# Kernel optimization log

Hardware: AMD Instinct MI355X
Metric: run time of the kernel (lower is better)

## Reference

```python
"""Hybrid bidirectional encoder layer (parallel head groups: multi-scale pooling mixer + multi-head latent attention), dense SwiGLU FFN and gated per-layer input embeddings.

Inputs:  x_prompt (BATCH, SEQ, D_MODEL), x_sample (DEC_BATCH, DEC_SEQ, D_MODEL),
         p_prompt (DEPTH, BATCH, SEQ, PLE_DIM), p_sample (DEPTH, DEC_BATCH, DEC_SEQ, PLE_DIM),
         followed by the per-layer parameters (stacked along a leading DEPTH axis).
Outputs: (y_prompt (BATCH, SEQ, D_MODEL), y_sample (DEC_BATCH, DEC_SEQ, D_MODEL)).
"""
import math
import jax, jax.numpy as jnp
from jax import lax

D_MODEL = 1024
BATCH = 16
SEQ = 2048
DEPTH = 1
DEC_BATCH = 8
DEC_SEQ = 2048

MIX_W = D_MODEL
POOL_W = MIX_W // 2
POOL_WINDOWS = (2, 4, 8, 16)
N_POOL_GROUPS = len(POOL_WINDOWS)
POOL_GC = POOL_W // N_POOL_GROUPS
N_HEADS = 8
QK_NOPE = 64
QK_ROPE = 32
QK_DIM = QK_NOPE + QK_ROPE
V_DIM = 64
Q_LORA = 384
KV_LORA = 256
ROPE_BASE = 10000.0
Q_BLOCK = 128
ATTN_SCALE = 1.0 / math.sqrt(QK_DIM)
IN_W = POOL_W + Q_LORA + KV_LORA + QK_ROPE
D_FF = int(math.ceil(D_MODEL * 8 / 3 / 256) * 256)
PLE_DIM = 256
EPS = 1e-6


def rms_norm(x, g):
    xf = x.astype(jnp.float32)
    y = xf * lax.rsqrt(jnp.mean(xf * xf, axis=-1, keepdims=True) + EPS)
    return (y * g.astype(jnp.float32)).astype(x.dtype)


def rope_tables(S, dtype):
    inv = ROPE_BASE ** (-jnp.arange(0, QK_ROPE, 2, dtype=jnp.float32) / QK_ROPE)
    ang = jnp.arange(S, dtype=jnp.float32)[:, None] * inv[None, :]
    return jnp.cos(ang).astype(dtype), jnp.sin(ang).astype(dtype)


def apply_rope(x, cos, sin):
    x1, x2 = jnp.split(x, 2, axis=-1)
    c = cos[None, :, None, :]
    s = sin[None, :, None, :]
    return jnp.concatenate([x1 * c - x2 * s, x1 * s + x2 * c], axis=-1)


def multiscale_pool(u, w_pool, pool_scale):
    B, S, _ = u.shape
    ug = u.reshape(B, S, N_POOL_GROUPS, POOL_GC)
    csum = jnp.cumsum(ug.astype(jnp.float32), axis=1)
    cs = jnp.concatenate([jnp.zeros_like(csum[:, :1]), csum], axis=1)
    t = jnp.arange(S)
    means = []
    for g, w in enumerate(POOL_WINDOWS):
        lo = jnp.clip(t - w // 2, 0, S)
        hi = jnp.clip(t - w // 2 + w, 0, S)
        csg = cs[:, :, g]
        cnt = (hi - lo).astype(jnp.float32)[None, :, None]
        means.append((csg[:, hi] - csg[:, lo]) / cnt)
    mean = jnp.stack(means, axis=2).astype(u.dtype)
    y = jnp.einsum('bsgc,gcd->bsgd', mean - ug, w_pool)
    return y.reshape(B, S, POOL_W) * pool_scale


def block_attention(q, k, v):
    B, S, H, D = q.shape
    nb = S // Q_BLOCK
    qb = q.reshape(B, nb, Q_BLOCK, H, D).transpose(1, 0, 2, 3, 4)

    def one(qblk):
        s = jnp.einsum('bqhd,bkhd->bhqk', qblk, k).astype(jnp.float32) * ATTN_SCALE
        p = jax.nn.softmax(s, axis=-1).astype(v.dtype)
        return jnp.einsum('bhqk,bkhd->bqhd', p, v)

    o = lax.map(one, qb)
    return o.transpose(1, 0, 2, 3, 4).reshape(B, S, H * V_DIM)


def encoder_layer(h, p, cos, sin, ln1, w_in, w_pool, pool_scale, q_a_norm, w_qb, kv_a_norm, w_kvb,
                  q_norm, k_norm, w_o, ln2, w_gate, w_up, w_down, ple_norm, w_ple_gate, w_ple_proj):
    B, S, _ = h.shape
    u = rms_norm(h, ln1)
    z = u @ w_in
    pool_in = z[..., :POOL_W]
    c_q = z[..., POOL_W:POOL_W + Q_LORA]
    c_kv = z[..., POOL_W + Q_LORA:POOL_W + Q_LORA + KV_LORA]
    k_r = z[..., POOL_W + Q_LORA + KV_LORA:]

    y_pool = multiscale_pool(pool_in, w_pool, pool_scale)

    q = (rms_norm(c_q, q_a_norm) @ w_qb).reshape(B, S, N_HEADS, QK_DIM)
    kv = (rms_norm(c_kv, kv_a_norm) @ w_kvb).reshape(B, S, N_HEADS, QK_NOPE + V_DIM)
    k_nope, v = kv[..., :QK_NOPE], kv[..., QK_NOPE:]
    k = jnp.concatenate([k_nope, jnp.broadcast_to(k_r[:, :, None, :], (B, S, N_HEADS, QK_ROPE))], axis=-1)
    q = rms_norm(q, q_norm)
    k = rms_norm(k, k_norm)
    q = jnp.concatenate([q[..., :QK_NOPE], apply_rope(q[..., QK_NOPE:], cos, sin)], axis=-1)
    k = jnp.concatenate([k[..., :QK_NOPE], apply_rope(k[..., QK_NOPE:], cos, sin)], axis=-1)
    y_att = block_attention(q, k, v)

    h = h + jnp.concatenate([y_pool, y_att], axis=-1) @ w_o

    u2 = rms_norm(h, ln2)
    h = h + (jax.nn.silu(u2 @ w_gate) * (u2 @ w_up)) @ w_down

    gate = jax.nn.sigmoid(rms_norm(h, ple_norm) @ w_ple_gate)
    return h + gate * (p @ w_ple_proj)


def setup_inputs(seed: int = 0) -> dict:
    key = jax.random.key(seed)
    ks = jax.random.split(key, 24)
    f = jnp.float32

    def nrm(k, shape, fan_in):
        return jax.random.normal(k, shape, f) * (fan_in ** -0.5)

    def gain(k, shape):
        return 1.0 + 0.1 * jax.random.normal(k, shape, f)

    L = DEPTH
    return {
        "x_prompt": jax.random.normal(ks[0], (BATCH, SEQ, D_MODEL), f),
        "x_sample": jax.random.normal(ks[1], (DEC_BATCH, DEC_SEQ, D_MODEL), f),
        "p_prompt": jax.random.normal(ks[2], (DEPTH, BATCH, SEQ, PLE_DIM), f),
        "p_sample": jax.random.normal(ks[3], (DEPTH, DEC_BATCH, DEC_SEQ, PLE_DIM), f),
        "ln1": gain(ks[4], (L, D_MODEL)),
        "w_in": nrm(ks[5], (L, D_MODEL, IN_W), D_MODEL),
        "w_pool": nrm(ks[6], (L, N_POOL_GROUPS, POOL_GC, POOL_GC), POOL_GC),
        "pool_scale": gain(ks[7], (L, POOL_W)),
        "q_a_norm": gain(ks[8], (L, Q_LORA)),
        "w_qb": nrm(ks[9], (L, Q_LORA, N_HEADS * QK_DIM), Q_LORA),
        "kv_a_norm": gain(ks[10], (L, KV_LORA)),
        "w_kvb": nrm(ks[11], (L, KV_LORA, N_HEADS * (QK_NOPE + V_DIM)), KV_LORA),
        "q_norm": gain(ks[12], (L, QK_DIM)),
        "k_norm": gain(ks[13], (L, QK_DIM)),
        "w_o": nrm(ks[14], (L, MIX_W, D_MODEL), MIX_W),
        "ln2": gain(ks[15], (L, D_MODEL)),
        "w_gate": nrm(ks[16], (L, D_MODEL, D_FF), D_MODEL),
        "w_up": nrm(ks[17], (L, D_MODEL, D_FF), D_MODEL),
        "w_down": nrm(ks[18], (L, D_FF, D_MODEL), D_FF),
        "ple_norm": gain(ks[19], (L, D_MODEL)),
        "w_ple_gate": nrm(ks[20], (L, D_MODEL, D_MODEL), D_MODEL),
        "w_ple_proj": nrm(ks[21], (L, PLE_DIM, D_MODEL), PLE_DIM),
    }


def reference(x_prompt, x_sample, p_prompt, p_sample, ln1, w_in, w_pool, pool_scale, q_a_norm, w_qb,
              kv_a_norm, w_kvb, q_norm, k_norm, w_o, ln2, w_gate, w_up, w_down, ple_norm, w_ple_gate,
              w_ple_proj):
    def run(x, p):
        cos, sin = rope_tables(x.shape[1], x.dtype)
        h = x
        for i in range(DEPTH):
            h = encoder_layer(h, p[i], cos, sin, ln1[i], w_in[i], w_pool[i], pool_scale[i], q_a_norm[i],
                              w_qb[i], kv_a_norm[i], w_kvb[i], q_norm[i], k_norm[i], w_o[i], ln2[i],
                              w_gate[i], w_up[i], w_down[i], ple_norm[i], w_ple_gate[i], w_ple_proj[i])
        return h

    y_prompt = run(x_prompt, p_prompt)
    y_sample = run(x_sample, p_sample)
    return (y_prompt, y_sample)
```

## Files before the change

kernel.hip:

```cpp
#include <hip/hip_runtime.h>
#include <cstdio>
#include <cstdint>

namespace pg8 {
#define PG8_LAS __attribute__((address_space(3)))
typedef unsigned short bf16_t;
typedef short bf16x8 __attribute__((ext_vector_type(8)));
typedef float f32x4 __attribute__((ext_vector_type(4)));
typedef unsigned u32x4 __attribute__((ext_vector_type(4)));
constexpr int BM = 256, BK = 64, HALF = 128, HTB = HALF * BK * 2  , STAGE_BYTES = 8 * HTB, NXCD = 8, WGM = 8;

__host__ __device__ __forceinline__ int lds_byte(int r, int c) { const int st = (r >> 4) * 2 + (c >> 5), rr = r & 15, cc = c & 31, ob = rr * 64 + cc * 2; return st * 1024 + (ob ^ (((ob >> 9) & 1) << 5)); }
__host__ __device__ __forceinline__ void stage_rc(int b, int& R, int& C) { const int st = b / 1024, sb = b % 1024, swz = sb ^ (((sb >> 9) & 1) << 5); R = (st >> 1) * 16 + swz / 64; C = (st & 1) * 32 + (swz % 64) / 2; }
__host__ __device__ __forceinline__ int perm32(int rho) { const int n = rho >> 4, i = rho & 15; return 8 * (i >> 2) + 4 * n + (i & 3); }

struct Unit { int pm, pn; };
struct Gemm { const bf16_t* A; const bf16_t* Bt; int M, N, K, lda; };

struct StaticOrder {
    int nM, nN, nwg, G, c;
    __host__ __device__ void init(int M, int N, int G_, int c_) { nM = M / BM; nN = N / BM; nwg = nM * nN; G = G_; c = c_; }
    __host__ __device__ bool next(int i, Unit& u) const {
        const long L = (long)i * G + c; if (L >= nwg) return false;
        int wgid = (int)L; { const int q = nwg / NXCD, r = nwg % NXCD, xcd = wgid % NXCD, off = wgid / NXCD; wgid = (xcd < r ? xcd * (q + 1) : r * (q + 1) + (xcd - r) * q) + off; }
// ... 9 lines not shown

constexpr int MROWS = 49152, SEQ = 2048, MPROMPT = 32768;
constexpr float NEPS = 1e-6f;
__device__ __forceinline__ u32x4 pack8(const f32x4 a, const f32x4 b) { u32x4 w; w.x = cvt_pk_bf16(a[0], a[1]); w.y = cvt_pk_bf16(a[2], a[3]); w.z = cvt_pk_bf16(b[0], b[1]); w.w = cvt_pk_bf16(b[2], b[3]); return w; }
__device__ __forceinline__ float sq8(const f32x4 a, const f32x4 b) { return (a[0] * a[0] + a[1] * a[1]) + (a[2] * a[2] + a[3] * a[3]) + (b[0] * b[0] + b[1] * b[1]) + (b[2] * b[2] + b[3] * b[3]); }
__device__ __forceinline__ float red_fq(float s) { s += __shfl_xor(s, 16); s += __shfl_xor(s, 32); return s; }
__device__ __forceinline__ float bflo(unsigned w) { return __uint_as_float(w << 16); }
__device__ __forceinline__ float bfhi(unsigned w) { return __uint_as_float(w & 0xffff0000u); }
#define EPI_ROWS_BEGIN _Pragma("unroll") for (int ai = 0; ai < 2; ++ai) _Pragma("unroll") for (int m = 0; m < 4; ++m) { int row = u.pm * BM + ai * HALF + wr * 64 + m * 16 + fr; asm volatile("" : "+v"(row) :: "memory");
#define EPI_ROWS_END }

struct EpiIn {
    static constexpr bool PERM = true, AFTER_DRAIN = false;
    bf16_t* z; const float* ss1; float* ss_q; float* ss_kv; float* ss_kr; float* krr; const float* kn_g; const float* tab;
    __device__ __forceinline__ void operator()(const f32x4 (&acc)[2][2][4][2], const Unit& u, int wr, int wc, int fr, int fq) const {
        const int colt = u.pn * BM + wc * 32 + 8 * fq;
        EPI_ROWS_BEGIN
            const float rs = 1.0f / sqrtf(ss1[row] * (1.0f / 1024.0f) + NEPS);
            f32x4 v00 = acc[ai][0][m][0] * rs, v01 = acc[ai][0][m][1] * rs, v10 = acc[ai][1][m][0] * rs, v11 = acc[ai][1][m][1] * rs;
            bf16_t* zr = z + (size_t)row * 1280 + colt;
            if (u.pn != 3) {
                *(u32x4*)(zr) = pack8(v00, v01); *(u32x4*)(zr + HALF) = pack8(v10, v11);
                if (u.pn == 2 || u.pn == 4) { const float s = red_fq(sq8(v00, v01) + sq8(v10, v11)); if (fq == 0) atomicAdd((u.pn == 2 ? ss_q : ss_kv) + row, s); }
            } else {
                *(u32x4*)(zr) = pack8(v00, v01);
                { const float s = red_fq(sq8(v00, v01)); if (fq == 0) atomicAdd(ss_q + row, s); }
                if (wc == 0) {
                    const float s = red_fq(sq8(v10, v11)); if (fq == 0) ss_kr[row] = s;
                    const int t = row & (SEQ - 1); const float* tb = tab + ((size_t)t * 16 + 4 * fq) * 2;
                    const f32x4 cs0 = *(const f32x4*)(tb), cs1 = *(const f32x4*)(tb + 4);
                    const f32x4 g1 = *(const f32x4*)(kn_g + 64 + 4 * fq), g2 = *(const f32x4*)(kn_g + 80 + 4 * fq);
                    f32x4 o0, o1;
                    { const float a = v10[0] * g1[0], b = v10[1] * g2[0]; o0[0] = a * cs0[0] - b * cs0[1]; o0[1] = a * cs0[1] + b * cs0[0]; }
                    { const float a = v10[2] * g1[1], b = v10[3] * g2[1]; o0[2] = a * cs0[2] - b * cs0[3]; o0[3] = a * cs0[3] + b * cs0[2]; }
                    { const float a = v11[0] * g1[2], b = v11[1] * g2[2]; o1[0] = a * cs1[0] - b * cs1[1]; o1[1] = a * cs1[1] + b * cs1[0]; }
                    { const float a = v11[2] * g1[3], b = v11[3] * g2[3]; o1[2] = a * cs1[2] - b * cs1[3]; o1[3] = a * cs1[3] + b * cs1[2]; }
                    float* kr = krr + (size_t)row * 32 + 8 * fq; *(f32x4*)kr = o0; *(f32x4*)(kr + 4) = o1;
                }
            }
        EPI_ROWS_END
    }
};
struct EpiQ {
    static constexpr bool PERM = true, AFTER_DRAIN = false;
    bf16_t* Q; const float* ss_q; float* hss;
    __device__ __forceinline__ void operator()(const f32x4 (&acc)[2][2][4][2], const Unit& u, int wr, int wc, int fr, int fq) const {
        const int s0 = u.pn * 8 + wc, s1 = s0 + 4; const int h0 = s0 / 3, p0 = s0 - 3 * h0, h1 = s1 / 3, p1 = s1 - 3 * h1;
        EPI_ROWS_BEGIN
            const float rs = 1.0f / sqrtf(ss_q[row] * (1.0f / 384.0f) + NEPS);
            const int b = row >> 11, t = row & (SEQ - 1);
            const f32x4 v00 = acc[ai][0][m][0] * rs, v01 = acc[ai][0][m][1] * rs, v10 = acc[ai][1][m][0] * rs, v11 = acc[ai][1][m][1] * rs;
            *(u32x4*)(Q + ((size_t)(b * 8 + h0) * SEQ + t) * 96 + p0 * 32 + 8 * fq) = pack8(v00, v01);
            *(u32x4*)(Q + ((size_t)(b * 8 + h1) * SEQ + t) * 96 + p1 * 32 + 8 * fq) = pack8(v10, v11);
            const float q0 = red_fq(sq8(v00, v01)), q1 = red_fq(sq8(v10, v11));
            if (fq == 0) { atomicAdd(hss + (size_t)h0 * MROWS + row, q0); atomicAdd(hss + (size_t)h1 * MROWS + row, q1); }
        EPI_ROWS_END
    }
};
struct EpiKV {
    static constexpr bool PERM = true, AFTER_DRAIN = false;
    bf16_t* K; bf16_t* V; const float* ss_kv; const float* ss_kr; const float* krr; const float* kn_g;
    __device__ __forceinline__ void operator()(const f32x4 (&acc)[2][2][4][2], const Unit& u, int wr, int wc, int fr, int fq) const {
        const int h = 2 * u.pn + (wc & 1);
        EPI_ROWS_BEGIN
            const float rs = 1.0f / sqrtf(ss_kv[row] * (1.0f / 256.0f) + NEPS);
            const int b = row >> 11, t = row & (SEQ - 1);
            f32x4 v00 = acc[ai][0][m][0] * rs, v01 = acc[ai][0][m][1] * rs, v10 = acc[ai][1][m][0] * rs, v11 = acc[ai][1][m][1] * rs;
            if (wc >= 2) {
                bf16_t* vp = V + ((size_t)(b * 8 + h) * SEQ + t) * 64 + 8 * fq;
                *(u32x4*)(vp) = pack8(v00, v01); *(u32x4*)(vp + 32) = pack8(v10, v11);
            } else {
                const float tot = red_fq(sq8(v00, v01) + sq8(v10, v11));
                const float sk = 1.0f / sqrtf((tot + ss_kr[row]) * (1.0f / 96.0f) + NEPS);
                const f32x4 g00 = *(const f32x4*)(kn_g + 8 * fq), g01 = *(const f32x4*)(kn_g + 8 * fq + 4), g10 = *(const f32x4*)(kn_g + 32 + 8 * fq), g11 = *(const f32x4*)(kn_g + 36 + 8 * fq);
                v00 = v00 * g00 * sk; v01 = v01 * g01 * sk; v10 = v10 * g10 * sk; v11 = v11 * g11 * sk;
                bf16_t* kp = K + ((size_t)(b * 8 + h) * SEQ + t) * 96 + 8 * fq;
                *(u32x4*)(kp) = pack8(v00, v01); *(u32x4*)(kp + 32) = pack8(v10, v11);
                const float* kr = krr + (size_t)row * 32 + 8 * fq; const f32x4 r0 = *(const f32x4*)kr * sk, r1 = *(const f32x4*)(kr + 4) * sk;
                *(u32x4*)(kp + 64) = pack8(r0, r1);
            }
        EPI_ROWS_END
    }
};
struct EpiRes {
    static constexpr bool PERM = true, AFTER_DRAIN = false;
    const float* xa; const float* xb; float* out; bf16_t* hb; float* ss;
    __device__ __forceinline__ void operator()(const f32x4 (&acc)[2][2][4][2], const Unit& u, int wr, int wc, int fr, int fq) const {
        const int colt = u.pn * BM + wc * 32 + 8 * fq;
        EPI_ROWS_BEGIN
            const float* br = (row < MPROMPT ? xa + (size_t)row * 1024 : xb + (size_t)(row - MPROMPT) * 1024) + colt;
            float s = 0.f;
#pragma unroll
            for (int bj = 0; bj < 2; ++bj) {
                const f32x4 h0 = *(const f32x4*)(br + bj * HALF) + acc[ai][bj][m][0], h1 = *(const f32x4*)(br + bj * HALF + 4) + acc[ai][bj][m][1];
                float* o = out + (size_t)row * 1024 + colt + bj * HALF; *(f32x4*)o = h0; *(f32x4*)(o + 4) = h1;
                *(u32x4*)(hb + (size_t)row * 1024 + colt + bj * HALF) = pack8(h0, h1);
                s += sq8(h0, h1);
            }
            s = red_fq(s); if (fq == 0) atomicAdd(ss + row, s);
        EPI_ROWS_END
    }
};
struct EpiSwiglu {
    static constexpr bool PERM = true, AFTER_DRAIN = false;
    bf16_t* act; const float* ss2;
    __device__ __forceinline__ void operator()(const f32x4 (&acc)[2][2][4][2], const Unit& u, int wr, int wc, int fr, int fq) const {
        const int colt = u.pn * HALF + wc * 32 + 8 * fq;
        EPI_ROWS_BEGIN
            const float rs = 1.0f / sqrtf(ss2[row] * (1.0f / 1024.0f) + NEPS);
            f32x4 a[2];
#pragma unroll
            for (int n = 0; n < 2; ++n) { const f32x4 g = acc[ai][0][m][n] * rs, w = acc[ai][1][m][n] * rs;
#pragma unroll
                for (int e = 0; e < 4; ++e) a[n][e] = g[e] * __builtin_amdgcn_rcpf(1.0f + __builtin_amdgcn_exp2f(-1.4426950408889634f * g[e])) * w[e]; }
            *(u32x4*)(act + (size_t)row * 2816 + colt) = pack8(a[0], a[1]);
        EPI_ROWS_END
    }
};
struct EpiStore {
    static constexpr bool PERM = true, AFTER_DRAIN = false;
    bf16_t* o;
    __device__ __forceinline__ void operator()(const f32x4 (&acc)[2][2][4][2], const Unit& u, int wr, int wc, int fr, int fq) const {
        const int colt = u.pn * BM + wc * 32 + 8 * fq;
        EPI_ROWS_BEGIN
#pragma unroll
            for (int bj = 0; bj < 2; ++bj) *(u32x4*)(o + (size_t)row * 1024 + colt + bj * HALF) = pack8(acc[ai][bj][m][0], acc[ai][bj][m][1]);
        EPI_ROWS_END
    }
};
struct EpiFinal {
    static constexpr bool PERM = true, AFTER_DRAIN = false;
    float* out; const bf16_t* proj; const float* ss3;
    __device__ __forceinline__ void operator()(const f32x4 (&acc)[2][2][4][2], const Unit& u, int wr, int wc, int fr, int fq) const {
        const int colt = u.pn * BM + wc * 32 + 8 * fq;
        EPI_ROWS_BEGIN
            const float rs = 1.0f / sqrtf(ss3[row] * (1.0f / 1024.0f) + NEPS);
#pragma unroll
            for (int bj = 0; bj < 2; ++bj) {
                float* o = out + (size_t)row * 1024 + colt + bj * HALF; const u32x4 pj = *(const u32x4*)(proj + (size_t)row * 1024 + colt + bj * HALF);
                f32x4 h0 = *(const f32x4*)o, h1 = *(const f32x4*)(o + 4);
                const float pf[8] = {bflo(pj.x), bfhi(pj.x), bflo(pj.y), bfhi(pj.y), bflo(pj.z), bfhi(pj.z), bflo(pj.w), bfhi(pj.w)};
#pragma unroll
                for (int e = 0; e < 4; ++e) { const float g0 = acc[ai][bj][m][0][e] * rs, g1 = acc[ai][bj][m][1][e] * rs;
                    h0[e] += pf[e] * __builtin_amdgcn_rcpf(1.0f + __builtin_amdgcn_exp2f(-1.4426950408889634f * g0));
                    h1[e] += pf[4 + e] * __builtin_amdgcn_rcpf(1.0f + __builtin_amdgcn_exp2f(-1.4426950408889634f * g1)); }
                *(f32x4*)o = h0; *(f32x4*)(o + 4) = h1;
            }
        EPI_ROWS_END
    }
};

template <class Epi, class Sched, bool ALIGN_EPI = false, bool SP2 = false>
__device__ __forceinline__ void gemm_phase(PG8_LAS unsigned char* lds, const Gemm g, const Sched& S, const Epi& E) {
    const int tid = threadIdx.x, wid = __builtin_amdgcn_readfirstlane(tid >> 6), lane = tid & 63, wr = wid >> 2, wc = wid & 3, fr = lane & 15, fq = lane >> 4;
    const int K = g.K, nt = K / BK;
    unsigned voffA[2], voffB[2];
#pragma unroll
    for (int i = 0; i < 2; ++i) { int R, C; stage_rc(tid * 16 + i * 8192, R, C); const int Rb = Epi::PERM ? ((R & ~31) + perm32(R & 31)) : R;
        voffA[i] = (unsigned)(R * g.lda + C) * 2u; voffB[i] = (unsigned)(Rb * K + C) * 2u; }
    const size_t kstep = (size_t)(BK * 2);
    const size_t hstepA = (size_t)HALF * g.lda * 2, hstepB = (size_t)HALF * K * 2;
    const size_t tstepA = 2 * hstepA, tstepB = 2 * hstepB;
    const unsigned ldsw = (unsigned)wid * 1024u;
    const int aoff = lds_byte(wr * 64 + fr, fq * 8), boff = lds_byte(wc * 32 + fr, fq * 8);
#define PG8_SA(b, h) (((b) * 2 + (h)) * HTB)
#define PG8_SB(b, h) ((4 + (b) * 2 + (h)) * HTB)
#define PG8_STAGE(bufoff, gbase, voff) do { _Pragma("unroll") for (int _i = 0; _i < 2; ++_i) \
        __builtin_amdgcn_global_load_lds((const unsigned*)((const char*)(gbase) + (voff)[_i]), (PG8_LAS unsigned*)(lds + (bufoff) + ldsw + _i * 8192), 16, 0, 0); } while (0)
#define PG8_LDA(dst, b, h) do { _Pragma("unroll") for (int m = 0; m < 4; ++m) _Pragma("unroll") for (int k = 0; k < 2; ++k) dst[m][k] = *(const PG8_LAS bf16x8*)(lds + PG8_SA(b, h) + aoff + m * 2048 + k * 1024); } while (0)
#define PG8_LDB(dst, b, h) do { _Pragma("unroll") for (int n = 0; n < 2; ++n) _Pragma("unroll") for (int k = 0; k < 2; ++k) dst[n][k] = *(const PG8_LAS bf16x8*)(lds + PG8_SB(b, h) + boff + n * 2048 + k * 1024); } while (0)
#define PG8_MMA(ai, bj, At, Bt) do { __builtin_amdgcn_s_setprio(1); _Pragma("unroll") for (int m = 0; m < 4; ++m) _Pragma("unroll") for (int n = 0; n < 2; ++n) _Pragma("unroll") for (int k = 0; k < 2; ++k) \
        acc[ai][bj][m][n] = __builtin_amdgcn_mfma_f32_16x16x32_bf16(Bt[n][k], At[m][k], acc[ai][bj][m][n], 0, 0, 0); __builtin_amdgcn_s_setprio(0); } while (0)
#define PG8_WAIT_V(n) asm volatile("s_waitcnt vmcnt(" #n ")" ::: "memory")
#define PG8_WAIT_L(n) asm volatile("s_waitcnt lgkmcnt(" #n ")" ::: "memory")
#define PG8_BAR __builtin_amdgcn_s_barrier()
#define PG8_SCHED __builtin_amdgcn_sched_barrier(0)
    Unit cur, nxt; int ui = 0;
    if (!S.next(0, cur)) return;
    f32x4 acc[2][2][4][2];
#pragma unroll
    for (int a = 0; a < 2; ++a)
#pragma unroll
        for (int b = 0; b < 2; ++b)
#pragma unroll
            for (int m = 0; m < 4; ++m)
#pragma unroll
                for (int n = 0; n < 2; ++n) acc[a][b][m][n] = (f32x4){0.f, 0.f, 0.f, 0.f};
    bf16x8 At[4][2], B0[2][2], B1[2][2];
    const char* cA = (const char*)g.A + (size_t)cur.pm * tstepA; const char* cB = (const char*)g.Bt + (size_t)cur.pn * tstepB;
    S.a_ready(cur);
    if constexpr (SP2) {
        PG8_STAGE(PG8_SB(0, 0), cB, voffB); PG8_STAGE(PG8_SB(0, 1), cB + hstepB, voffB); PG8_STAGE(PG8_SA(0, 0), cA, voffA); PG8_STAGE(PG8_SA(0, 1), cA + hstepA, voffA);
        if (wr == 1) PG8_BAR;
        PG8_WAIT_V(2); PG8_BAR;
        PG8_STAGE(PG8_SB(1, 0), cB + kstep, voffB); PG8_STAGE(PG8_SA(1, 0), cA + kstep, voffA); PG8_STAGE(PG8_SB(1, 1), cB + hstepB + kstep, voffB);
        PG8_WAIT_V(6); PG8_BAR;
    } else {
        PG8_STAGE(PG8_SB(0, 0), cB, voffB); PG8_STAGE(PG8_SA(0, 0), cA, voffA); PG8_STAGE(PG8_SB(0, 1), cB + hstepB, voffB); PG8_STAGE(PG8_SA(0, 1), cA + hstepA, voffA);
        if (wr == 1) PG8_BAR;
        PG8_WAIT_V(4); PG8_BAR;
        PG8_STAGE(PG8_SB(1, 0), cB + kstep, voffB); PG8_STAGE(PG8_SA(1, 0), cA + kstep, voffA); PG8_STAGE(PG8_SB(1, 1), cB + hstepB + kstep, voffB);
        PG8_WAIT_V(6); PG8_BAR;
    }
    for (;;) {
        const bool has_next = S.next(ui + 1, nxt);
        const char* nA = has_next ? (const char*)g.A + (size_t)nxt.pm * tstepA : cA; const char* nB = has_next ? (const char*)g.Bt + (size_t)nxt.pn * tstepB : cB;
#pragma nounroll
        for (int t = 0; t < nt; t += 2) {
            const bool last = (t == nt - 2);
            const char* a1 = cA + (size_t)(t + 1) * kstep;
            const char* a2 = last ? nA : cA + (size_t)(t + 2) * kstep; const char* b2 = last ? nB : cB + (size_t)(t + 2) * kstep;
            const char* a3 = a2 + kstep; const char* b3 = b2 + kstep;
            if (last && has_next) S.a_ready(nxt);
            if constexpr (SP2) {
            PG8_LDB(B0, 0, 0); PG8_LDB(B1, 0, 1); PG8_SCHED; PG8_LDA(At, 0, 0); PG8_STAGE(PG8_SA(1, 1), a1 + hstepA, voffA);
            PG8_WAIT_V(8); PG8_WAIT_L(0); PG8_BAR; PG8_MMA(0, 0, At, B0); PG8_MMA(0, 1, At, B1); PG8_BAR; PG8_SCHED;
            PG8_LDA(At, 0, 1); PG8_STAGE(PG8_SB(0, 0), b2, voffB); PG8_STAGE(PG8_SB(0, 1), b2 + hstepB, voffB); PG8_STAGE(PG8_SA(0, 0), a2, voffA);
            PG8_WAIT_V(8); PG8_WAIT_L(0); PG8_BAR; PG8_MMA(1, 0, At, B0); PG8_MMA(1, 1, At, B1); PG8_BAR; PG8_SCHED;
            PG8_LDB(B0, 1, 0); PG8_LDB(B1, 1, 1); PG8_SCHED; PG8_LDA(At, 1, 0); PG8_STAGE(PG8_SA(0, 1), a2 + hstepA, voffA);
            PG8_WAIT_V(8); PG8_WAIT_L(0); PG8_BAR; PG8_MMA(0, 0, At, B0); PG8_MMA(0, 1, At, B1); PG8_BAR; PG8_SCHED;
            PG8_LDA(At, 1, 1); PG8_STAGE(PG8_SB(1, 0), b3, voffB); PG8_STAGE(PG8_SB(1, 1), b3 + hstepB, voffB); PG8_STAGE(PG8_SA(1, 0), a3, voffA);
            PG8_WAIT_V(8); PG8_WAIT_L(0); PG8_BAR; PG8_MMA(1, 0, At, B0); PG8_MMA(1, 1, At, B1); PG8_BAR; PG8_SCHED;
            } else {
            PG8_LDB(B0, 0, 0); PG8_SCHED; PG8_LDA(At, 0, 0); PG8_STAGE(PG8_SA(1, 1), a1 + hstepA, voffA);
            PG8_WAIT_L(8); PG8_BAR; PG8_WAIT_L(0); PG8_MMA(0, 0, At, B0); PG8_BAR; PG8_SCHED;
            PG8_LDB(B1, 0, 1); PG8_STAGE(PG8_SB(0, 0), b2, voffB);
            PG8_BAR; PG8_WAIT_L(0); PG8_MMA(0, 1, At, B1); PG8_BAR;
            PG8_LDA(At, 0, 1); PG8_STAGE(PG8_SA(0, 0), a2, voffA);
            PG8_BAR; PG8_WAIT_L(0); PG8_MMA(1, 0, At, B0); PG8_BAR; PG8_SCHED;
// ... 291 lines not shown
    if (threadIdx.x == 0) {
        unsigned* bar = b.bar;
        __builtin_amdgcn_s_waitcnt(0);
        unsigned nloc = b.st[0], nx = b.st[1];
        if (nloc == 0u) { xcd_barrier_complete(bar, b.x, nloc, nx); b.st[0] = nloc; b.st[1] = nx; }
        const unsigned old = xb_add(&bar[XB_XSUB(b.x)], 1u);
        const unsigned gen = old / nloc;
        if (old + 1u == (gen + 1u) * nloc) {
            __builtin_amdgcn_fence(__ATOMIC_RELEASE, "agent");
            asm volatile("s_waitcnt vmcnt(0)" ::: "memory");
            const unsigned og = xb_add(&bar[XB_TOP], 1u);
            const unsigned tg = og / nx;
            if (og + 1u == (tg + 1u) * nx) xb_add(&bar[XB_TOPGEN], 1u);
            else XB_SPIN(xb_ld(&bar[XB_TOPGEN]) == tg, bar);
            __builtin_amdgcn_fence(__ATOMIC_ACQUIRE, "agent");
            xb_add(&bar[XB_XGEN(b.x)], 1u);
            asm volatile("s_waitcnt vmcnt(0)" ::: "memory");
        } else {
            XB_SPIN(xb_ld(&bar[XB_XGEN(b.x)]) == gen, bar);
            __builtin_amdgcn_fence(__ATOMIC_ACQUIRE, "agent");
            asm volatile("s_waitcnt vmcnt(0)" ::: "memory");
        }
    }
    __syncthreads();
}


struct Frame {
    LAS unsigned char* lds; volatile LAS unsigned* MISC; gu32* ctl;
    int tid, lane, wave, vcu, G;
};
struct Args { const float* in[22]; float* out; unsigned char* ws; int ph_lo, ph_hi; };

__device__ __forceinline__ float wave_sum(float v) {
#pragma unroll
    for (int o = 1; o < 64; o <<= 1) v += __shfl_xor(v, o);
    return v;
}
enum { MAP_ID = 0, MAP_IN = 1, MAP_QB = 2, MAP_KVB = 3, MAP_GU = 4 };
__device__ __forceinline__ int map_col(int map, int n) {
    if (map == MAP_IN) { if (n < 896) return n; if (n < 928) { const int i = n - 896, pr = i >> 1; return 1152 + ((i & 1) ? 16 + pr : pr); } if (n < 1024) return -1; return 896 + (n - 1024); }
    if (map == MAP_QB) { const int slab = n >> 5, c = n & 31, head = slab / 3, part = slab - 3 * head; const int lg = part < 2 ? part * 32 + c : 64 + ((c & 1) ? 16 + (c >> 1) : (c >> 1)); return head * 96 + lg; }
    if (map == MAP_KVB) { const int t = n >> 8, r = n & 255, bj = r >> 7, wc = (r >> 5) & 3, c = r & 31; return (2 * t + (wc & 1)) * 128 + (wc >> 1) * 64 + bj * 32 + c; }
    if (map == MAP_GU) { const int pn = n >> 8, r = n & 255; return ((r >> 7) ? 2816 : 0) + pn * 128 + (r & 127); }
    return n;
}
__device__ __forceinline__ void p0_transpose_item(const float* W, const float* W2, int ldw, const float* gain, bf16* WT, int ldt, int kdst0, int nblk, int map, LAS float* scr, int item, int lane) {
    const int kb = item / nblk, nb = item - kb * nblk, k0 = 64 * kb, n0 = 32 * nb;
    int col = map_col(map, n0 + (lane & 31)); const float* src = W; if (map == MAP_GU && col >= 2816) { col -= 2816; src = W2; }
#pragma unroll 8
    for (int i = 0; i < 32; ++i) { const int kk = 2 * i + (lane >> 5); float v = col >= 0 ? src[(size_t)(k0 + kk) * ldw + col] : 0.f; if (gain) v *= gain[k0 + kk]; scr[kk * 33 + (lane & 31)] = v; }
    LDS_WAIT(); asm volatile("" ::: "memory");
    const int c = lane & 7;
#pragma unroll
    for (int j = 0; j < 4; ++j) { const int n = (lane >> 3) + 8 * j; const LAS float* s = scr + (8 * c) * 33 + n;
        v4u o; o.x = pk2(s[0 * 33], s[1 * 33]); o.y = pk2(s[2 * 33], s[3 * 33]); o.z = pk2(s[4 * 33], s[5 * 33]); o.w = pk2(s[6 * 33], s[7 * 33]);
        *(GAS v4u*)(WT + (size_t)(n0 + n) * ldt + kdst0 + k0 + 8 * c) = o; }
    LDS_WAIT(); asm volatile("" ::: "memory");
}
__device__ __forceinline__ void p0_prologue(Frame& F, const Args& a) {
    unsigned char* ws = a.ws;
    LAS float* scr = (LAS float*)(F.lds + RING_OFF + F.wave * 16384);
    const int gw = F.vcu * NWAVES + F.wave, NGW = F.G * NWAVES;
    const int gt = F.vcu * (NWAVES * 64) + F.tid, NGT = F.G * NWAVES * 64;
    { v4u* zp = (v4u*)(ws + WS_SSZ); const v4u zz = {0u, 0u, 0u, 0u}; for (int i = gt; i < (int)(SSZ_BYTES / 16); i += NGT) zp[i] = zz; }
    { float* tab = (float*)(ws + WS_TAB); for (int i = gt; i < SEQL * 16; i += NGT) { const int t = i >> 4, f = i & 15; const float ang = (float)t * powf(10000.0f, -(float)(2 * f) / 32.0f); tab[2 * i] = cosf(ang); tab[2 * i + 1] = sinf(ang); } }
    {
        const float *ln1 = a.in[4], *w_in = a.in[5], *qan = a.in[8], *w_qb = a.in[9], *kvan = a.in[10], *w_kvb = a.in[11], *w_o = a.in[14], *ln2 = a.in[15], *w_gate = a.in[16], *w_up = a.in[17], *w_down = a.in[18], *plen = a.in[19], *w_pg = a.in[20], *w_pp = a.in[21];
        constexpr int I_IN = (1024 / 64) * (1280 / 32), I_QB = (384 / 64) * (768 / 32), I_KVB = (256 / 64) * (1024 / 32), I_O = (512 / 64) * (1024 / 32), I_GU = (1024 / 64) * (5632 / 32), I_D = (2816 / 64) * (1024 / 32), I_PG = (1024 / 64) * (1024 / 32), I_PP = (256 / 64) * (1024 / 32);
        constexpr int NITEMS = I_IN + I_QB + I_KVB + I_O + I_GU + I_D + I_PG + I_PP;
        for (int it = gw; it < NITEMS; it += NGW) {
            int r = it;
            if (r < I_IN) { p0_transpose_item(w_in, nullptr, 1184, ln1, (bf16*)(ws + WS_WIN), 1024, 0, 1280 / 32, MAP_IN, scr, r, F.lane); continue; } r -= I_IN;
            if (r < I_QB) { p0_transpose_item(w_qb, nullptr, 768, qan, (bf16*)(ws + WS_WQB), 384, 0, 768 / 32, MAP_QB, scr, r, F.lane); continue; } r -= I_QB;
            if (r < I_KVB) { p0_transpose_item(w_kvb, nullptr, 1024, kvan, (bf16*)(ws + WS_WKVB), 256, 0, 1024 / 32, MAP_KVB, scr, r, F.lane); continue; } r -= I_KVB;
            if (r < I_O) { p0_transpose_item(w_o + (size_t)512 * 1024, nullptr, 1024, nullptr, (bf16*)(ws + WS_WO), 1024, 512, 1024 / 32, MAP_ID, scr, r, F.lane); continue; } r -= I_O;
            if (r < I_GU) { p0_transpose_item(w_gate, w_up, 2816, ln2, (bf16*)(ws + WS_WGU), 1024, 0, 5632 / 32, MAP_GU, scr, r, F.lane); continue; } r -= I_GU;
            if (r < I_D) { p0_transpose_item(w_down, nullptr, 1024, nullptr, (bf16*)(ws + WS_WD), 2816, 0, 1024 / 32, MAP_ID, scr, r, F.lane); continue; } r -= I_D;
            if (r < I_PG) { p0_transpose_item(w_pg, nullptr, 1024, plen, (bf16*)(ws + WS_WPG), 1024, 0, 1024 / 32, MAP_ID, scr, r, F.lane); continue; } r -= I_PG;
            p0_transpose_item(w_pp, nullptr, 1024, nullptr, (bf16*)(ws + WS_WPP), 256, 0, 1024 / 32, MAP_ID, scr, r, F.lane);
        }
    }
    {
        const float *w_pool = a.in[6], *psc = a.in[7], *w_o = a.in[14]; bf16* WO = (bf16*)(ws + WS_WO);
        for (int o = gt; o < 512 * 1024; o += NGT) { const int n = o & 1023, kk = o >> 10, g = kk >> 7; const float* wp = w_pool + (size_t)kk * 128; const float* sc = psc + g * 128; const float* wo = w_o + (size_t)(g * 128) * 1024 + n;
            float acc = 0.f;
#pragma unroll 8
            for (int j = 0; j < 128; ++j) acc = fmaf(wp[j] * sc[j], wo[(size_t)j * 1024], acc);
            WO[(size_t)n * 1024 + kk] = (bf16)f2bf(acc); }
    }
    {
        bf16* XB = (bf16*)(ws + WS_XB); bf16* PB = (bf16*)(ws + WS_PB); float* ss1 = (float*)(ws + WS_SS1);
        for (int m = gw; m < M; m += NGW) {
            const float* xrow = m < MPR ? a.in[0] + (size_t)m * DM : a.in[1] + (size_t)(m - MPR) * DM;
            const float* prow = m < MPR ? a.in[2] + (size_t)m * 256 : a.in[3] + (size_t)(m - MPR) * 256;
            const GAS f32x4* xr = (const GAS f32x4*)xrow + F.lane; f32x4 v[4]; float s = 0.f;
#pragma unroll
            for (int j = 0; j < 4; ++j) { v[j] = xr[64 * j]; s += (v[j].x * v[j].x + v[j].y * v[j].y) + (v[j].z * v[j].z + v[j].w * v[j].w); }
            const f32x4 pv = ((const GAS f32x4*)prow)[F.lane];
            s = wave_sum(s); if (F.lane == 0) ss1[m] = s;
            GAS unsigned long long* o8 = (GAS unsigned long long*)(XB + (size_t)m * DM) + F.lane;
#pragma unroll
            for (int j = 0; j < 4; ++j) o8[64 * j] = (unsigned long long)pk2(v[j].x, v[j].y) | ((unsigned long long)pk2(v[j].z, v[j].w) << 32);
            ((GAS unsigned long long*)(PB + (size_t)m * 256))[F.lane] = (unsigned long long)pk2(pv.x, pv.y) | ((unsigned long long)pk2(pv.z, pv.w) << 32);
        }
    }
}
__device__ __forceinline__ void pool_phase(Frame& F, const bf16* Z, bf16* Y) {
    const int gt = F.vcu * (NWAVES * 64) + F.tid, NGT = F.G * NWAVES * 64;
    for (int idx = gt; idx < M * 64; idx += NGT) {
        const int row = idx >> 6, c8 = idx & 63, t = row & (SEQL - 1), w = 2 << (c8 >> 4);
        int lo = t - (w >> 1), hi = lo + w; lo = lo < 0 ? 0 : lo; hi = hi > SEQL ? SEQL : hi;
        const bf16* zb = Z + (size_t)(row - t) * 1280 + c8 * 8;
        float s[8];
#pragma unroll
        for (int e = 0; e < 8; ++e) s[e] = 0.f;
        for (int j = lo; j < hi; ++j) { const v4u wv = *(const GAS v4u*)(zb + (size_t)j * 1280);
            s[0] += __uint_as_float(wv.x << 16); s[1] += __uint_as_float(wv.x & 0xffff0000u); s[2] += __uint_as_float(wv.y << 16); s[3] += __uint_as_float(wv.y & 0xffff0000u);
            s[4] += __uint_as_float(wv.z << 16); s[5] += __uint_as_float(wv.z & 0xffff0000u); s[6] += __uint_as_float(wv.w << 16); s[7] += __uint_as_float(wv.w & 0xffff0000u); }
        const v4u cv = *(const GAS v4u*)(zb + (size_t)t * 1280); const float inv = 1.0f / (float)(hi - lo);
        v4u o; o.x = pk2(s[0] * inv - __uint_as_float(cv.x << 16), s[1] * inv - __uint_as_float(cv.x & 0xffff0000u)); o.y = pk2(s[2] * inv - __uint_as_float(cv.y << 16), s[3] * inv - __uint_as_float(cv.y & 0xffff0000u));
        o.z = pk2(s[4] * inv - __uint_as_float(cv.z << 16), s[5] * inv - __uint_as_float(cv.z & 0xffff0000u)); o.w = pk2(s[6] * inv - __uint_as_float(cv.w << 16), s[7] * inv - __uint_as_float(cv.w & 0xffff0000u));
        *(GAS v4u*)(Y + (size_t)row * 1024 + c8 * 8) = o;
    }
}

__global__ void __launch_bounds__(NWAVES * 64, 2) mega_fwd(Args args) {
    extern __shared__ __attribute__((aligned(16))) unsigned char lds[];
    Frame F;
    F.lds = (LAS unsigned char*)lds; F.MISC = (volatile LAS unsigned*)(F.lds + MISC_OFF);
    F.tid = threadIdx.x; F.lane = F.tid & 63; F.wave = __builtin_amdgcn_readfirstlane(F.tid >> 6);
    F.G = gridDim.x; { const int bx = blockIdx.x; F.vcu = (F.G % 8 == 0) ? (bx % 8) * (F.G / 8) + bx / 8 : bx; }
    unsigned char* ws = args.ws; F.ctl = (gu32*)(ws + WS_CTL);
    for (int u = F.tid; u < (LDS_BYTES - LDSCTL_OFF) / 4; u += NWAVES * 64) ((LAS unsigned*)(F.lds + LDSCTL_OFF))[u] = 0u;
    __syncthreads();
    XcdBarrier bar = xcd_barrier_post((unsigned*)(F.ctl + CW_BAR), F.MISC + 8);
    const int lo = args.ph_lo, hi = args.ph_hi;
#ifndef PHMASK
#define PHMASK 0x1ff
#endif
#define IN(k) (((PHMASK >> (k)) & 1) && lo <= (k) && (k) < hi)
#define SEAM(k) do { if (IN(k) && IN((k) + 1)) xcd_barrier(bar); } while (0)
    float* ssz = (float*)(ws + WS_SSZ); float *ss_q = ssz, *ss_kv = ssz + M, *ss2 = ssz + 2 * (size_t)M, *ss3 = ssz + 3 * (size_t)M, *hss = ssz + 5 * (size_t)M;
    float* ss1 = (float*)(ws + WS_SS1); float* ss_kr = ss1 + M; float* krr = (float*)(ws + WS_KRR); const float* tab = (const float*)(ws + WS_TAB);
    float* out = args.out;

    if (IN(0)) { p0_prologue(F, args); } SEAM(0);
    if (IN(1)) {
        pg8::Gemm g{(const pg8::bf16_t*)(ws + WS_XB), (const pg8::bf16_t*)(ws + WS_WIN), M, 1280, 1024, 1024}; pg8::StaticOrder S; S.init(M, 1280, F.G, (int)blockIdx.x);
        pg8::EpiIn E{(pg8::bf16_t*)(ws + WS_Z), ss1, ss_q, ss_kv, ss_kr, krr, args.in[13], tab};
        pg8::gemm_phase<pg8::EpiIn, pg8::StaticOrder, true, true>(F.lds + RING_OFF, g, S, E);
    } SEAM(1);
    if (IN(2)) {
#ifndef NOPOOL
        pool_phase(F, (const bf16*)(ws + WS_Z), (bf16*)(ws + WS_Y)); VM_WAIT();
#endif
#ifndef NOQ
        { pg8::Gemm g{(const pg8::bf16_t*)(ws + WS_Z) + 512, (const pg8::bf16_t*)(ws + WS_WQB), M, 768, 384, 1280}; pg8::StaticOrder S; S.init(M, 768, F.G, (int)blockIdx.x);
          pg8::EpiQ E{(pg8::bf16_t*)(ws + WS_Q), ss_q, hss};
          pg8::gemm_phase<pg8::EpiQ, pg8::StaticOrder, true, true>(F.lds + RING_OFF, g, S, E); }
#endif
#ifndef NOKV
        { pg8::Gemm g{(const pg8::bf16_t*)(ws + WS_Z) + 1024, (const pg8::bf16_t*)(ws + WS_WKVB), M, 1024, 256, 1280}; pg8::StaticOrder S; S.init(M, 1024, F.G, (int)blockIdx.x);
          pg8::EpiKV E{(pg8::bf16_t*)(ws + WS_K), (pg8::bf16_t*)(ws + WS_V), ss_kv, ss_kr, krr, args.in[13]};
          pg8::gemm_phase<pg8::EpiKV, pg8::StaticOrder, true, true>(F.lds + RING_OFF, g, S, E); }
#endif
    } SEAM(2);
    if (IN(3)) {
        const att::AttnArgs A{(const att::bf16_t*)(ws + WS_Q), (const att::bf16_t*)(ws + WS_K), (const att::bf16_t*)(ws + WS_V), hss, args.in[12], tab, (att::bf16_t*)(ws + WS_Y)};
        for (int i = 0; i < 6; ++i) { const int u = i * 256 + F.vcu; if (u < 1536) { const int bh = u >> 3, qb = u & 7; att::attn_unit(A, bh >> 3, bh & 7, qb * 256, (att::LCH*)(F.lds + RING_OFF)); } }
    } SEAM(3);
    if (IN(4)) {
        pg8::Gemm g{(const pg8::bf16_t*)(ws + WS_Y), (const pg8::bf16_t*)(ws + WS_WO), M, 1024, 1024, 1024}; pg8::StaticOrder S; S.init(M, 1024, F.G, (int)blockIdx.x);
        pg8::EpiRes E{args.in[0], args.in[1], out, (pg8::bf16_t*)(ws + WS_HB), ss2};
        pg8::gemm_phase<pg8::EpiRes, pg8::StaticOrder, true, true>(F.lds + RING_OFF, g, S, E);
    } SEAM(4);
    if (IN(5)) {
        pg8::Gemm g{(const pg8::bf16_t*)(ws + WS_HB), (const pg8::bf16_t*)(ws + WS_WGU), M, 5632, 1024, 1024}; pg8::StaticOrder S; S.init(M, 5632, F.G, (int)blockIdx.x);
        pg8::EpiSwiglu E{(pg8::bf16_t*)(ws + WS_ACT), ss2};
        pg8::gemm_phase<pg8::EpiSwiglu, pg8::StaticOrder, true, true>(F.lds + RING_OFF, g, S, E);
    } SEAM(5);
    if (IN(6)) {
        pg8::Gemm g{(const pg8::bf16_t*)(ws + WS_ACT), (const pg8::bf16_t*)(ws + WS_WD), M, 1024, 2816, 2816}; pg8::StaticOrder S; S.init(M, 1024, F.G, (int)blockIdx.x);
        pg8::EpiRes E{out, out + (size_t)MPR * DM, out, (pg8::bf16_t*)(ws + WS_HB), ss3};
        pg8::gemm_phase<pg8::EpiRes, pg8::StaticOrder, true, true>(F.lds + RING_OFF, g, S, E);
    } SEAM(6);
    if (IN(7)) {
        pg8::Gemm g{(const pg8::bf16_t*)(ws + WS_PB), (const pg8::bf16_t*)(ws + WS_WPP), M, 1024, 256, 256}; pg8::StaticOrder S; S.init(M, 1024, F.G, (int)blockIdx.x);
        pg8::EpiStore E{(pg8::bf16_t*)(ws + WS_PROJ)};
        pg8::gemm_phase<pg8::EpiStore, pg8::StaticOrder, true, true>(F.lds + RING_OFF, g, S, E);
    } SEAM(7);
    if (IN(8)) {
        pg8::Gemm g{(const pg8::bf16_t*)(ws + WS_HB), (const pg8::bf16_t*)(ws + WS_WPG), M, 1024, 1024, 1024}; pg8::StaticOrder S; S.init(M, 1024, F.G, (int)blockIdx.x);
        pg8::EpiFinal E{out, (const pg8::bf16_t*)(ws + WS_PROJ), ss3};
        pg8::gemm_phase<pg8::EpiFinal, pg8::StaticOrder, true, true>(F.lds + RING_OFF, g, S, E);
    }
#undef IN
#undef SEAM
}

static int launch_fast(void* const* d_in, void* d_out, void* d_ws, size_t ws_size, hipStream_t stream, int ph_lo, int ph_hi) {
    static int grid = 0;
    if (grid == 0) {
        if (ws_size < WS_END) { fprintf(stderr, "kernel_launch: workspace too small: %zu < %zu\n", ws_size, (size_t)WS_END); grid = -1; return -1; }
        int dev = 0, cus = 0, per_cu = 0;
        if (hipGetDevice(&dev) != hipSuccess || hipDeviceGetAttribute(&cus, hipDeviceAttributeMultiprocessorCount, dev) != hipSuccess) { grid = -1; return -1; }
        if (hipFuncSetAttribute((const void*)mega_fwd, hipFuncAttributeMaxDynamicSharedMemorySize, LDS_BYTES) != hipSuccess) { fprintf(stderr, "kernel_launch: hipFuncSetAttribute failed\n"); grid = -1; return -1; }
        if (hipOccupancyMaxActiveBlocksPerMultiprocessor(&per_cu, (const void*)mega_fwd, NWAVES * 64, LDS_BYTES) != hipSuccess || per_cu < 1) fprintf(stderr, "kernel_launch: note: occupancy query reports %d\n", per_cu);
        (void)hipGetLastError();
        grid = cus;
    }
    if (grid < 0) return -1;
    if (hipMemsetAsync((char*)d_ws + WS_CTL, 0, CTL_ZERO_BYTES, stream) != hipSuccess) return -1;
    Args a{};
    for (int i = 0; i < 22; ++i) a.in[i] = (const float*)d_in[i];
    a.out = (float*)d_out; a.ws = (unsigned char*)d_ws; a.ph_lo = ph_lo; a.ph_hi = ph_hi;
    hipLaunchKernelGGL(mega_fwd, dim3(grid), dim3(NWAVES * 64), LDS_BYTES, stream, a);
    const hipError_t le = hipPeekAtLastError();
    if (le != hipSuccess) { fprintf(stderr, "kernel_launch: launch failed: %s\n", hipGetErrorName(le)); return -1; }
    return 0;
}

extern "C" void kernel_launch(void* const* d_in, const int* in_sizes, int n_in, void* d_out, int out_size, void* d_ws, size_t ws_size, hipStream_t stream) {
  (void)in_sizes; (void)n_in; (void)out_size;
  launch_fast(d_in, d_out, d_ws, ws_size, stream, 0, NPH);
}
```

Before: 1.982 ms.

## Drop fp32 residual round-trips, keep residual in bf16, restructure prologue loops

The attention-output and FFN-down epilogues no longer write the fp32 residual stream to the output. The residual is carried only as bf16 in the HB buffer, updated in place, and the final epilogue reads it back from bf16. The weight-folding prologue now has each lane compute eight output columns per item with a vectorised store. The input-cast loop handles two rows per wave so more loads are in flight. A REPEAT_MASK macro is added to rerun phases for timing experiments. The residual path now carries extra bf16 rounding, which changes numerics relative to the fp32 reference.

```diff
diff --git a/kernel.hip b/kernel.hip
--- a/kernel.hip
+++ b/kernel.hip
@@ -115,9 +115,9 @@
         EPI_ROWS_END
     }
 };
-struct EpiRes {
+struct EpiResX {
     static constexpr bool PERM = true, AFTER_DRAIN = false;
-    const float* xa; const float* xb; float* out; bf16_t* hb; float* ss;
+    const float* xa; const float* xb; bf16_t* hb; float* ss;
     __device__ __forceinline__ void operator()(const f32x4 (&acc)[2][2][4][2], const Unit& u, int wr, int wc, int fr, int fq) const {
         const int colt = u.pn * BM + wc * 32 + 8 * fq;
         EPI_ROWS_BEGIN
@@ -126,8 +126,26 @@
 #pragma unroll
             for (int bj = 0; bj < 2; ++bj) {
                 const f32x4 h0 = *(const f32x4*)(br + bj * HALF) + acc[ai][bj][m][0], h1 = *(const f32x4*)(br + bj * HALF + 4) + acc[ai][bj][m][1];
-                float* o = out + (size_t)row * 1024 + colt + bj * HALF; *(f32x4*)o = h0; *(f32x4*)(o + 4) = h1;
                 *(u32x4*)(hb + (size_t)row * 1024 + colt + bj * HALF) = pack8(h0, h1);
+                s += sq8(h0, h1);
+            }
+            s = red_fq(s); if (fq == 0) atomicAdd(ss + row, s);
+        EPI_ROWS_END
+    }
+};
+struct EpiResB {
+    static constexpr bool PERM = true, AFTER_DRAIN = false;
+    bf16_t* hb; float* ss;
+    __device__ __forceinline__ void operator()(const f32x4 (&acc)[2][2][4][2], const Unit& u, int wr, int wc, int fr, int fq) const {
+        const int colt = u.pn * BM + wc * 32 + 8 * fq;
+        EPI_ROWS_BEGIN
+            float s = 0.f;
+#pragma unroll
+            for (int bj = 0; bj < 2; ++bj) {
+                bf16_t* hp = hb + (size_t)row * 1024 + colt + bj * HALF; const u32x4 w = *(const u32x4*)hp;
+                const f32x4 b0 = {bflo(w.x), bfhi(w.x), bflo(w.y), bfhi(w.y)}, b1 = {bflo(w.z), bfhi(w.z), bflo(w.w), bfhi(w.w)};
+                const f32x4 h0 = b0 + acc[ai][bj][m][0], h1 = b1 + acc[ai][bj][m][1];
+                *(u32x4*)hp = pack8(h0, h1);
                 s += sq8(h0, h1);
             }
             s = red_fq(s); if (fq == 0) atomicAdd(ss + row, s);
@@ -163,21 +181,22 @@
 };
 struct EpiFinal {
     static constexpr bool PERM = true, AFTER_DRAIN = false;
-    float* out; const bf16_t* proj; const float* ss3;
+    float* out; const bf16_t* hb; const bf16_t* proj; const float* ss3;
     __device__ __forceinline__ void operator()(const f32x4 (&acc)[2][2][4][2], const Unit& u, int wr, int wc, int fr, int fq) const {
         const int colt = u.pn * BM + wc * 32 + 8 * fq;
         EPI_ROWS_BEGIN
             const float rs = 1.0f / sqrtf(ss3[row] * (1.0f / 1024.0f) + NEPS);
 #pragma unroll
             for (int bj = 0; bj < 2; ++bj) {
-                float* o = out + (size_t)row * 1024 + colt + bj * HALF; const u32x4 pj = *(const u32x4*)(proj + (size_t)row * 1024 + colt + bj * HALF);
-                f32x4 h0 = *(const f32x4*)o, h1 = *(const f32x4*)(o + 4);
+                const size_t off = (size_t)row * 1024 + colt + bj * HALF;
+                const u32x4 pj = *(const u32x4*)(proj + off), hw = *(const u32x4*)(hb + off);
+                f32x4 h0 = {bflo(hw.x), bfhi(hw.x), bflo(hw.y), bfhi(hw.y)}, h1 = {bflo(hw.z), bfhi(hw.z), bflo(hw.w), bfhi(hw.w)};
                 const float pf[8] = {bflo(pj.x), bfhi(pj.x), bflo(pj.y), bfhi(pj.y), bflo(pj.z), bfhi(pj.z), bflo(pj.w), bfhi(pj.w)};
 #pragma unroll
                 for (int e = 0; e < 4; ++e) { const float g0 = acc[ai][bj][m][0][e] * rs, g1 = acc[ai][bj][m][1][e] * rs;
                     h0[e] += pf[e] * __builtin_amdgcn_rcpf(1.0f + __builtin_amdgcn_exp2f(-1.4426950408889634f * g0));
                     h1[e] += pf[4 + e] * __builtin_amdgcn_rcpf(1.0f + __builtin_amdgcn_exp2f(-1.4426950408889634f * g1)); }
-                *(f32x4*)o = h0; *(f32x4*)(o + 4) = h1;
+                float* o = out + off; *(f32x4*)o = h0; *(f32x4*)(o + 4) = h1;
             }
         EPI_ROWS_END
     }
@@ -635,27 +654,42 @@
         }
     }
     {
-        const float *w_pool = a.in[6], *psc = a.in[7], *w_o = a.in[14]; bf16* WO = (bf16*)(ws + WS_WO);
-        for (int o = gt; o < 512 * 1024; o += NGT) { const int n = o & 1023, kk = o >> 10, g = kk >> 7; const float* wp = w_pool + (size_t)kk * 128; const float* sc = psc + g * 128; const float* wo = w_o + (size_t)(g * 128) * 1024 + n;
-            float acc = 0.f;
-#pragma unroll 8
-            for (int j = 0; j < 128; ++j) acc = fmaf(wp[j] * sc[j], wo[(size_t)j * 1024], acc);
-            WO[(size_t)n * 1024 + kk] = (bf16)f2bf(acc); }
+        const float* __restrict__ w_pool = a.in[6]; const float* __restrict__ psc = a.in[7]; const float* __restrict__ w_o = a.in[14]; bf16* WO = (bf16*)(ws + WS_WO);
+        for (int it = gw; it < 1024; it += NGW) {
+            const int kb = it >> 4, nb = it & 15, kk0 = kb * 8, g = kk0 >> 7, n = nb * 64 + F.lane;
+            const float* wo = w_o + (size_t)(g * 128) * 1024 + n; const float* wp = w_pool + (size_t)kk0 * 128; const float* sc = psc + g * 128;
+            float acc[8];
+#pragma unroll
+            for (int e = 0; e < 8; ++e) acc[e] = 0.f;
+#pragma unroll 16
+            for (int j = 0; j < 128; ++j) { const float w = wo[(size_t)j * 1024] * sc[j];
+#pragma unroll
+                for (int e = 0; e < 8; ++e) acc[e] = fmaf(wp[e * 128 + j], w, acc[e]); }
+            v4u o; o.x = pk2(acc[0], acc[1]); o.y = pk2(acc[2], acc[3]); o.z = pk2(acc[4], acc[5]); o.w = pk2(acc[6], acc[7]);
+            *(GAS v4u*)(WO + (size_t)n * 1024 + kk0) = o;
+        }
     }
     {
         bf16* XB = (bf16*)(ws + WS_XB); bf16* PB = (bf16*)(ws + WS_PB); float* ss1 = (float*)(ws + WS_SS1);
-        for (int m = gw; m < M; m += NGW) {
-            const float* xrow = m < MPR ? a.in[0] + (size_t)m * DM : a.in[1] + (size_t)(m - MPR) * DM;
-            const float* prow = m < MPR ? a.in[2] + (size_t)m * 256 : a.in[3] + (size_t)(m - MPR) * 256;
-            const GAS f32x4* xr = (const GAS f32x4*)xrow + F.lane; f32x4 v[4]; float s = 0.f;
-#pragma unroll
-            for (int j = 0; j < 4; ++j) { v[j] = xr[64 * j]; s += (v[j].x * v[j].x + v[j].y * v[j].y) + (v[j].z * v[j].z + v[j].w * v[j].w); }
-            const f32x4 pv = ((const GAS f32x4*)prow)[F.lane];
-            s = wave_sum(s); if (F.lane == 0) ss1[m] = s;
-            GAS unsigned long long* o8 = (GAS unsigned long long*)(XB + (size_t)m * DM) + F.lane;
-#pragma unroll
-            for (int j = 0; j < 4; ++j) o8[64 * j] = (unsigned long long)pk2(v[j].x, v[j].y) | ((unsigned long long)pk2(v[j].z, v[j].w) << 32);
-            ((GAS unsigned long long*)(PB + (size_t)m * 256))[F.lane] = (unsigned long long)pk2(pv.x, pv.y) | ((unsigned long long)pk2(pv.z, pv.w) << 32);
+        for (int m0 = 2 * gw; m0 < M; m0 += 2 * NGW) {
+            f32x4 v[2][4], pv[2];
+#pragma unroll
+            for (int r = 0; r < 2; ++r) { const int m = m0 + r;
+                const float* xrow = m < MPR ? a.in[0] + (size_t)m * DM : a.in[1] + (size_t)(m - MPR) * DM;
+                const float* prow = m < MPR ? a.in[2] + (size_t)m * 256 : a.in[3] + (size_t)(m - MPR) * 256;
+                const GAS f32x4* xr = (const GAS f32x4*)xrow + F.lane;
+#pragma unroll
+                for (int j = 0; j < 4; ++j) v[r][j] = xr[64 * j];
+                pv[r] = ((const GAS f32x4*)prow)[F.lane]; }
+#pragma unroll
+            for (int r = 0; r < 2; ++r) { const int m = m0 + r; float s = 0.f;
+#pragma unroll
+                for (int j = 0; j < 4; ++j) s += (v[r][j].x * v[r][j].x + v[r][j].y * v[r][j].y) + (v[r][j].z * v[r][j].z + v[r][j].w * v[r][j].w);
+                s = wave_sum(s); if (F.lane == 0) ss1[m] = s;
+                GAS unsigned long long* o8 = (GAS unsigned long long*)(XB + (size_t)m * DM) + F.lane;
+#pragma unroll
+                for (int j = 0; j < 4; ++j) o8[64 * j] = (unsigned long long)pk2(v[r][j].x, v[r][j].y) | ((unsigned long long)pk2(v[r][j].z, v[r][j].w) << 32);
+                ((GAS unsigned long long*)(PB + (size_t)m * 256))[F.lane] = (unsigned long long)pk2(pv[r].x, pv[r].y) | ((unsigned long long)pk2(pv[r].z, pv[r].w) << 32); }
         }
     }
 }
@@ -693,24 +727,29 @@
 #define PHMASK 0x1ff
 #endif
 #define IN(k) (((PHMASK >> (k)) & 1) && lo <= (k) && (k) < hi)
+#ifndef REPEAT_MASK
+#define REPEAT_MASK 0
+#endif
+#define REPS(k) for (int rep = 0; rep < 1 + ((REPEAT_MASK >> (k)) & 1); ++rep)
+    float* spare = (float*)(ws + 38 * MiB);
 #define SEAM(k) do { if (IN(k) && IN((k) + 1)) xcd_barrier(bar); } while (0)
     float* ssz = (float*)(ws + WS_SSZ); float *ss_q = ssz, *ss_kv = ssz + M, *ss2 = ssz + 2 * (size_t)M, *ss3 = ssz + 3 * (size_t)M, *hss = ssz + 5 * (size_t)M;
     float* ss1 = (float*)(ws + WS_SS1); float* ss_kr = ss1 + M; float* krr = (float*)(ws + WS_KRR); const float* tab = (const float*)(ws + WS_TAB);
     float* out = args.out;
 
-    if (IN(0)) { p0_prologue(F, args); } SEAM(0);
-    if (IN(1)) {
+    if (IN(0)) REPS(0) { p0_prologue(F, args); } SEAM(0);
+    if (IN(1)) REPS(1) {
         pg8::Gemm g{(const pg8::bf16_t*)(ws + WS_XB), (const pg8::bf16_t*)(ws + WS_WIN), M, 1280, 1024, 1024}; pg8::StaticOrder S; S.init(M, 1280, F.G, (int)blockIdx.x);
-        pg8::EpiIn E{(pg8::bf16_t*)(ws + WS_Z), ss1, ss_q, ss_kv, ss_kr, krr, args.in[13], tab};
+        pg8::EpiIn E{(pg8::bf16_t*)(ws + WS_Z), ss1, rep ? spare : ss_q, rep ? spare : ss_kv, ss_kr, krr, args.in[13], tab};
         pg8::gemm_phase<pg8::EpiIn, pg8::StaticOrder, true, true>(F.lds + RING_OFF, g, S, E);
     } SEAM(1);
-    if (IN(2)) {
+    if (IN(2)) REPS(2) {
 #ifndef NOPOOL
         pool_phase(F, (const bf16*)(ws + WS_Z), (bf16*)(ws + WS_Y)); VM_WAIT();
 #endif
 #ifndef NOQ
         { pg8::Gemm g{(const pg8::bf16_t*)(ws + WS_Z) + 512, (const pg8::bf16_t*)(ws + WS_WQB), M, 768, 384, 1280}; pg8::StaticOrder S; S.init(M, 768, F.G, (int)blockIdx.x);
-          pg8::EpiQ E{(pg8::bf16_t*)(ws + WS_Q), ss_q, hss};
+          pg8::EpiQ E{(pg8::bf16_t*)(ws + WS_Q), ss_q, rep ? spare : hss};
           pg8::gemm_phase<pg8::EpiQ, pg8::StaticOrder, true, true>(F.lds + RING_OFF, g, S, E); }
 #endif
 #ifndef NOKV
@@ -719,33 +758,33 @@
           pg8::gemm_phase<pg8::EpiKV, pg8::StaticOrder, true, true>(F.lds + RING_OFF, g, S, E); }
 #endif
     } SEAM(2);
-    if (IN(3)) {
+    if (IN(3)) REPS(3) {
         const att::AttnArgs A{(const att::bf16_t*)(ws + WS_Q), (const att::bf16_t*)(ws + WS_K), (const att::bf16_t*)(ws + WS_V), hss, args.in[12], tab, (att::bf16_t*)(ws + WS_Y)};
         for (int i = 0; i < 6; ++i) { const int u = i * 256 + F.vcu; if (u < 1536) { const int bh = u >> 3, qb = u & 7; att::attn_unit(A, bh >> 3, bh & 7, qb * 256, (att::LCH*)(F.lds + RING_OFF)); } }
     } SEAM(3);
-    if (IN(4)) {
+    if (IN(4)) REPS(4) {
         pg8::Gemm g{(const pg8::bf16_t*)(ws + WS_Y), (const pg8::bf16_t*)(ws + WS_WO), M, 1024, 1024, 1024}; pg8::StaticOrder S; S.init(M, 1024, F.G, (int)blockIdx.x);
-        pg8::EpiRes E{args.in[0], args.in[1], out, (pg8::bf16_t*)(ws + WS_HB), ss2};
-        pg8::gemm_phase<pg8::EpiRes, pg8::StaticOrder, true, true>(F.lds + RING_OFF, g, S, E);
+        pg8::EpiResX E{args.in[0], args.in[1], (pg8::bf16_t*)(ws + WS_HB), rep ? spare : ss2};
+        pg8::gemm_phase<pg8::EpiResX, pg8::StaticOrder, true, true>(F.lds + RING_OFF, g, S, E);
     } SEAM(4);
-    if (IN(5)) {
+    if (IN(5)) REPS(5) {
         pg8::Gemm g{(const pg8::bf16_t*)(ws + WS_HB), (const pg8::bf16_t*)(ws + WS_WGU), M, 5632, 1024, 1024}; pg8::StaticOrder S; S.init(M, 5632, F.G, (int)blockIdx.x);
         pg8::EpiSwiglu E{(pg8::bf16_t*)(ws + WS_ACT), ss2};
         pg8::gemm_phase<pg8::EpiSwiglu, pg8::StaticOrder, true, true>(F.lds + RING_OFF, g, S, E);
     } SEAM(5);
     if (IN(6)) {
         pg8::Gemm g{(const pg8::bf16_t*)(ws + WS_ACT), (const pg8::bf16_t*)(ws + WS_WD), M, 1024, 2816, 2816}; pg8::StaticOrder S; S.init(M, 1024, F.G, (int)blockIdx.x);
-        pg8::EpiRes E{out, out + (size_t)MPR * DM, out, (pg8::bf16_t*)(ws + WS_HB), ss3};
-        pg8::gemm_phase<pg8::EpiRes, pg8::StaticOrder, true, true>(F.lds + RING_OFF, g, S, E);
+        pg8::EpiResB E{(pg8::bf16_t*)(ws + WS_HB), ss3};
+        pg8::gemm_phase<pg8::EpiResB, pg8::StaticOrder, true, true>(F.lds + RING_OFF, g, S, E);
     } SEAM(6);
-    if (IN(7)) {
+    if (IN(7)) REPS(7) {
         pg8::Gemm g{(const pg8::bf16_t*)(ws + WS_PB), (const pg8::bf16_t*)(ws + WS_WPP), M, 1024, 256, 256}; pg8::StaticOrder S; S.init(M, 1024, F.G, (int)blockIdx.x);
         pg8::EpiStore E{(pg8::bf16_t*)(ws + WS_PROJ)};
         pg8::gemm_phase<pg8::EpiStore, pg8::StaticOrder, true, true>(F.lds + RING_OFF, g, S, E);
     } SEAM(7);
     if (IN(8)) {
         pg8::Gemm g{(const pg8::bf16_t*)(ws + WS_HB), (const pg8::bf16_t*)(ws + WS_WPG), M, 1024, 1024, 1024}; pg8::StaticOrder S; S.init(M, 1024, F.G, (int)blockIdx.x);
-        pg8::EpiFinal E{out, (const pg8::bf16_t*)(ws + WS_PROJ), ss3};
+        pg8::EpiFinal E{out, (const pg8::bf16_t*)(ws + WS_HB), (const pg8::bf16_t*)(ws + WS_PROJ), ss3};
         pg8::gemm_phase<pg8::EpiFinal, pg8::StaticOrder, true, true>(F.lds + RING_OFF, g, S, E);
     }
 #undef IN
```

After: 1.848 ms. -6.8%, faster.
